# Kernel tuning notes

Hardware: AMD Instinct MI355X
Metric: run time of the kernel (lower is better)

## Reference

```python
"""Hybrid bidirectional encoder trunk (Hymba-style parallel head groups), 4 layers.

Each layer:  x += W_out [ gnorm(PoolMixer) | gnorm(MLA) | gnorm(Hyena) ] ( of W_in rmsnorm(x) )
             x += W_down( silu(dwconv3(gate)) * value ),  [gate|value] = W_up rmsnorm(x)
The same parameter arrays are applied to two request batches:
  x_prompt (BATCH, SEQ, D_MODEL)        -> y_prompt (BATCH, SEQ, D_MODEL)
  x_sample (DEC_BATCH, DEC_SEQ, D_MODEL) -> y_sample (DEC_BATCH, DEC_SEQ, D_MODEL)
All token mixers are bidirectional (no causal masks, centred windows, two-sided filters).
"""
import math
import jax, jax.numpy as jnp
from jax import lax

D_MODEL = 2048
BATCH = 8
SEQ = 2048
DEPTH = 4
DEC_BATCH = 16
DEC_SEQ = 2048

D_MIX = D_MODEL
POOL_DIM = D_MIX // 4
POOL_WINDOWS = (2, 4, 8, 16)
POOL_GROUP = POOL_DIM // len(POOL_WINDOWS)
MLA_HEADS = 8
QK_NOPE = 128
QK_ROPE = 64
QK_HEAD = QK_NOPE + QK_ROPE
V_HEAD = 128
MLA_DIM = MLA_HEADS * V_HEAD
Q_LORA = D_MODEL // 4
KV_LORA = D_MODEL // 8
ROPE_THETA = 10000.0
Q_BLOCK = 128
HY_DIM = D_MIX - POOL_DIM - MLA_DIM
HY_ORDER = 2
N_BANDS = 8
N_POS_FEAT = 1 + 2 * N_BANDS
FILT_HIDDEN = 64
HY_FAST_DECAY = 0.3
HY_SLOW_DECAY = 1.5
HY_DECAY_TARGET = 1e-2
D_FF = 5632
NORM_EPS = 1e-6
D_IN = POOL_DIM + Q_LORA + KV_LORA + QK_ROPE + (HY_ORDER + 1) * HY_DIM


def _rms_norm(x, g):
    xf = x.astype(jnp.float32)
    y = xf * lax.rsqrt(jnp.mean(xf * xf, axis=-1, keepdims=True) + NORM_EPS)
    return (y * g.astype(jnp.float32)).astype(x.dtype)


def _dwconv3(x, w, b):
    xp = jnp.pad(x, ((0, 0), (1, 1), (0, 0)))
    return xp[:, :-2] * w[0] + xp[:, 1:-1] * w[1] + xp[:, 2:] * w[2] + b


def _pool_mixer(u, pool_w, pool_scale):
    B, L, _ = u.shape
    uf = u.astype(jnp.float32)
    csum = jnp.concatenate([jnp.zeros((B, 1, POOL_DIM), jnp.float32), jnp.cumsum(uf, axis=1)], axis=1)
    pos = jnp.arange(L)
    outs = []
    for g, w in enumerate(POOL_WINDOWS):
        half = w // 2
        lo = jnp.maximum(pos - half, 0)
        hi = jnp.minimum(pos + half, L)
        sl = slice(g * POOL_GROUP, (g + 1) * POOL_GROUP)
        cg = csum[..., sl]
        mean = (cg[:, hi] - cg[:, lo]) / (hi - lo).astype(jnp.float32)[:, None]
        pooled = (mean - uf[..., sl]).astype(u.dtype)
        outs.append(pooled @ pool_w[g])
    return jnp.concatenate(outs, axis=-1) * pool_scale


def _rope(x, L):
    freqs = ROPE_THETA ** (-jnp.arange(0, QK_ROPE, 2, dtype=jnp.float32) / QK_ROPE)
    ang = jnp.arange(L, dtype=jnp.float32)[:, None] * freqs[None, :]
    cos = jnp.cos(ang)[None, :, None, :]
    sin = jnp.sin(ang)[None, :, None, :]
    xf = x.astype(jnp.float32)
    x1, x2 = xf[..., :QK_ROPE // 2], xf[..., QK_ROPE // 2:]
    return jnp.concatenate([x1 * cos - x2 * sin, x1 * sin + x2 * cos], axis=-1).astype(x.dtype)


def _mla(c_q, c_kv, k_pe, q_norm_g, w_uq, kv_norm_g, w_ukv, qh_g, kh_g):
    B, L, _ = c_q.shape
    q = (_rms_norm(c_q, q_norm_g) @ w_uq).reshape(B, L, MLA_HEADS, QK_HEAD)
    kv = (_rms_norm(c_kv, kv_norm_g) @ w_ukv).reshape(B, L, MLA_HEADS, QK_NOPE + V_HEAD)
    k_nope, v = kv[..., :QK_NOPE], kv[..., QK_NOPE:]
    k = jnp.concatenate([k_nope, jnp.broadcast_to(k_pe[:, :, None, :], (B, L, MLA_HEADS, QK_ROPE))], axis=-1)
    q = _rms_norm(q, qh_g)
    k = _rms_norm(k, kh_g)
    q = jnp.concatenate([q[..., :QK_NOPE], _rope(q[..., QK_NOPE:], L)], axis=-1)
    k = jnp.concatenate([k[..., :QK_NOPE], _rope(k[..., QK_NOPE:], L)], axis=-1)
    scale = QK_HEAD ** -0.5
    nblk = L // Q_BLOCK
    qb = q.reshape(B, nblk, Q_BLOCK, MLA_HEADS, QK_HEAD).transpose(1, 0, 2, 3, 4)

    def attend(q_blk):
        s = jnp.einsum('bqhd,bkhd->bhqk', q_blk, k, preferred_element_type=jnp.float32) * scale
        p = jax.nn.softmax(s, axis=-1).astype(v.dtype)
        return jnp.einsum('bhqk,bkhd->bqhd', p, v)

    o = lax.map(attend, qb)
    return o.transpose(1, 0, 2, 3, 4).reshape(B, L, MLA_DIM)


def _hyena_filter(L, w1, b1, freq, w2, b2, w3, b3):
    f32 = jnp.float32
    t = jnp.linspace(0.0, 1.0, L, dtype=f32)[:, None]
    w = 2.0 * math.pi * jnp.arange(L, dtype=f32)[:, None] / L
    bands = jnp.linspace(1e-4, N_BANDS - 1, N_BANDS, dtype=f32)[None, :]
    z = jnp.concatenate([t, jnp.cos(bands * w), -jnp.sin(bands * w)], axis=-1)
    fr = freq.astype(f32)
    h = jnp.sin(fr * (z @ w1.astype(f32) + b1.astype(f32)))
    h = jnp.sin(fr * (h @ w2.astype(f32) + b2.astype(f32)))
    h = (h @ w3.astype(f32) + b3.astype(f32)).reshape(L, 2, HY_DIM)
    max_decay = math.log(HY_DECAY_TARGET) / HY_FAST_DECAY
    min_decay = math.log(HY_DECAY_TARGET) / HY_SLOW_DECAY
    deltas = jnp.linspace(min_decay, max_decay, HY_DIM, dtype=f32)
    h = h * jnp.exp(-t * jnp.abs(deltas))[:, None, :]
    return jnp.concatenate([h[:, 0], jnp.zeros((1, HY_DIM), f32), h[:0:-1, 1]], axis=0)


def _hyena(u, conv_w, conv_b, bias, w1, b1, freq, w2, b2, w3, b3):
    B, L, _ = u.shape
    u = _dwconv3(u, conv_w, conv_b)
    x0, x1, v = u[..., :HY_DIM], u[..., HY_DIM:2 * HY_DIM], u[..., 2 * HY_DIM:]
    z = (v * x1).astype(jnp.float32)
    kern = _hyena_filter(L, w1, b1, freq, w2, b2, w3, b3)
    K = jnp.fft.rfft(kern, n=2 * L, axis=0)
    Z = jnp.fft.rfft(z, n=2 * L, axis=1)
    y = jnp.fft.irfft(Z * K[None], n=2 * L, axis=1)[:, :L] + z * bias.astype(jnp.float32)
    return (y * x0.astype(jnp.float32)).astype(u.dtype)


def _layer(x, attn_norm_g, w_in, pool_w, pool_scale, mla_q_norm_g, mla_w_uq, mla_kv_norm_g, mla_w_ukv,
           mla_q_head_norm_g, mla_k_head_norm_g, hy_conv_w, hy_conv_b, hy_filt_w1, hy_filt_b1, hy_filt_freq,
           hy_filt_w2, hy_filt_b2, hy_filt_w3, hy_filt_b3, hy_bias, grp_norm_g, w_out, ffn_norm_g, ffn_w_up,
           ffn_conv_w, ffn_conv_b, ffn_w_down):
    h = _rms_norm(x, attn_norm_g)
    proj = h @ w_in
    o0 = POOL_DIM
    o1 = o0 + Q_LORA
    o2 = o1 + KV_LORA
    o3 = o2 + QK_ROPE
    y_a = _pool_mixer(proj[..., :o0], pool_w, pool_scale)
    y_b = _mla(proj[..., o0:o1], proj[..., o1:o2], proj[..., o2:o3], mla_q_norm_g, mla_w_uq,
               mla_kv_norm_g, mla_w_ukv, mla_q_head_norm_g, mla_k_head_norm_g)
    y_c = _hyena(proj[..., o3:], hy_conv_w, hy_conv_b, hy_bias, hy_filt_w1, hy_filt_b1, hy_filt_freq,
                 hy_filt_w2, hy_filt_b2, hy_filt_w3, hy_filt_b3)
    mixed = jnp.concatenate([
        _rms_norm(y_a, grp_norm_g[:POOL_DIM]),
        _rms_norm(y_b, grp_norm_g[POOL_DIM:POOL_DIM + MLA_DIM]),
        _rms_norm(y_c, grp_norm_g[POOL_DIM + MLA_DIM:]),
    ], axis=-1)
    x = x + (mixed @ w_out).astype(x.dtype)
    h = _rms_norm(x, ffn_norm_g)
    up = h @ ffn_w_up
    gate = _dwconv3(up[..., :D_FF], ffn_conv_w, ffn_conv_b)
    act = jax.nn.silu(gate) * up[..., D_FF:]
    return x + (act @ ffn_w_down).astype(x.dtype)


def setup_inputs(seed: int = 0) -> dict:
    key = jax.random.key(seed)
    k = jax.random.split(key, 32)

    def nrm(i, shape, scale):
        return jax.random.normal(k[i], shape, jnp.float32) * scale

    def gain(i, shape):
        return 1.0 + nrm(i, shape, 0.02)

    L_ = DEPTH
    return {
        'x_prompt': nrm(0, (BATCH, SEQ, D_MODEL), 1.0),
        'x_sample': nrm(1, (DEC_BATCH, DEC_SEQ, D_MODEL), 1.0),
        'attn_norm_g': gain(2, (L_, D_MODEL)),
        'w_in': nrm(3, (L_, D_MODEL, D_IN), D_MODEL ** -0.5),
        'pool_w': nrm(4, (L_, len(POOL_WINDOWS), POOL_GROUP, POOL_GROUP), POOL_GROUP ** -0.5),
        'pool_scale': 1.0 + nrm(5, (L_, POOL_DIM), 0.1),
        'mla_q_norm_g': gain(6, (L_, Q_LORA)),
        'mla_w_uq': nrm(7, (L_, Q_LORA, MLA_HEADS * QK_HEAD), Q_LORA ** -0.5),
        'mla_kv_norm_g': gain(8, (L_, KV_LORA)),
        'mla_w_ukv': nrm(9, (L_, KV_LORA, MLA_HEADS * (QK_NOPE + V_HEAD)), KV_LORA ** -0.5),
        'mla_q_head_norm_g': gain(10, (L_, QK_HEAD)),
        'mla_k_head_norm_g': gain(11, (L_, QK_HEAD)),
        'hy_conv_w': nrm(12, (L_, 3, (HY_ORDER + 1) * HY_DIM), 3 ** -0.5),
        'hy_conv_b': nrm(13, (L_, (HY_ORDER + 1) * HY_DIM), 0.02),
        'hy_filt_w1': nrm(14, (L_, N_POS_FEAT, FILT_HIDDEN), N_POS_FEAT ** -0.5),
        'hy_filt_b1': nrm(15, (L_, FILT_HIDDEN), 0.1),
        'hy_filt_freq': 1.0 + nrm(16, (L_, FILT_HIDDEN), 0.1),
        'hy_filt_w2': nrm(17, (L_, FILT_HIDDEN, FILT_HIDDEN), FILT_HIDDEN ** -0.5),
        'hy_filt_b2': nrm(18, (L_, FILT_HIDDEN), 0.1),
        'hy_filt_w3': nrm(19, (L_, FILT_HIDDEN, 2 * HY_DIM), 0.1 * FILT_HIDDEN ** -0.5),
        'hy_filt_b3': nrm(20, (L_, 2 * HY_DIM), 0.01),
        'hy_bias': nrm(21, (L_, HY_DIM), 0.5),
        'grp_norm_g': gain(22, (L_, D_MIX)),
        'w_out': nrm(23, (L_, D_MIX, D_MODEL), D_MIX ** -0.5),
        'ffn_norm_g': gain(24, (L_, D_MODEL)),
        'ffn_w_up': nrm(25, (L_, D_MODEL, 2 * D_FF), D_MODEL ** -0.5),
        'ffn_conv_w': nrm(26, (L_, 3, D_FF), 3 ** -0.5),
        'ffn_conv_b': nrm(27, (L_, D_FF), 0.02),
        'ffn_w_down': nrm(28, (L_, D_FF, D_MODEL), D_FF ** -0.5),
    }


def reference(x_prompt, x_sample, attn_norm_g, w_in, pool_w, pool_scale, mla_q_norm_g, mla_w_uq,
              mla_kv_norm_g, mla_w_ukv, mla_q_head_norm_g, mla_k_head_norm_g, hy_conv_w, hy_conv_b,
              hy_filt_w1, hy_filt_b1, hy_filt_freq, hy_filt_w2, hy_filt_b2, hy_filt_w3, hy_filt_b3, hy_bias,
              grp_norm_g, w_out, ffn_norm_g, ffn_w_up, ffn_conv_w, ffn_conv_b, ffn_w_down):
    layer_params = (attn_norm_g, w_in, pool_w, pool_scale, mla_q_norm_g, mla_w_uq, mla_kv_norm_g, mla_w_ukv,
                    mla_q_head_norm_g, mla_k_head_norm_g, hy_conv_w, hy_conv_b, hy_filt_w1, hy_filt_b1,
                    hy_filt_freq, hy_filt_w2, hy_filt_b2, hy_filt_w3, hy_filt_b3, hy_bias, grp_norm_g, w_out,
                    ffn_norm_g, ffn_w_up, ffn_conv_w, ffn_conv_b, ffn_w_down)

    def run(x):
        for l in range(DEPTH):
            x = _layer(x, *[p[l] for p in layer_params])
        return x

    y_prompt = run(x_prompt)
    y_sample = run(x_sample)
    return (y_prompt, y_sample)
```

## Files before the change

kernel.hip:

```cpp
#include <hip/hip_runtime.h>
#include <cstdio>
#include <cstdint>
__device__ __forceinline__ int opq(int x) { asm volatile("" : "+v"(x)); return x; }
__device__ __forceinline__ int opq_s(int x) { asm volatile("" : "+s"(x)); return x; }
namespace pg8 {
#define PG8_LAS __attribute__((address_space(3)))
typedef unsigned short bf16_t;
typedef short bf16x8 __attribute__((ext_vector_type(8)));
typedef float f32x4 __attribute__((ext_vector_type(4)));
typedef unsigned u32x4 __attribute__((ext_vector_type(4)));
typedef int i32x4 __attribute__((ext_vector_type(4)));
template <bool I8> struct AccSel { typedef f32x4 T; }; template <> struct AccSel<true> { typedef i32x4 T; };
constexpr int BM = 256, BK = 64, HALF = 128, HTB = HALF * BK * 2  , STAGE_BYTES = 8 * HTB, NXCD = 8, WGM = 8;

__host__ __device__ __forceinline__ int lds_byte(int r, int c) { const int st = (r >> 4) * 2 + (c >> 5), rr = r & 15, cc = c & 31, ob = rr * 64 + cc * 2; return st * 1024 + (ob ^ (((ob >> 9) & 1) << 5)); }
__host__ __device__ __forceinline__ void stage_rc(int b, int& R, int& C) { const int st = b / 1024, sb = b % 1024, swz = sb ^ (((sb >> 9) & 1) << 5); R = (st >> 1) * 16 + swz / 64; C = (st & 1) * 32 + (swz % 64) / 2; }
__host__ __device__ __forceinline__ int perm32(int rho) { const int n = rho >> 4, i = rho & 15; return 8 * (i >> 2) + 4 * n + (i & 3); }

struct Unit { int pm, pn; };
struct Gemm { const bf16_t* A; const bf16_t* Bt; int M, N, K, lda; };

struct StaticOrder {
    int nM, nN, nwg, G, c;
    __host__ __device__ void init(int M, int N, int G_, int c_) { nM = M / BM; nN = N / BM; nwg = nM * nN; G = G_; c = c_; }
    __host__ __device__ bool next(int i, Unit& u) const {
        const long L = (long)i * G + c; if (L >= nwg) return false;
        int wgid = (int)L; { const int q = nwg / NXCD, r = nwg % NXCD, xcd = wgid % NXCD, off = wgid / NXCD; wgid = (xcd < r ? xcd * (q + 1) : r * (q + 1) + (xcd - r) * q) + off; }
        const int nig = WGM * nN, gid = wgid / nig, fm = gid * WGM, gsz = (nM - fm) < WGM ? (nM - fm) : WGM;
        u.pm = fm + ((wgid % nig) % gsz); u.pn = (wgid % nig) / gsz; return true;
    }
    __device__ __forceinline__ void a_ready(const Unit&) const {}
    __device__ __forceinline__ void done(const Unit&) const {}
};

__device__ __forceinline__ unsigned cvt_pk_bf16(float lo, float hi) { unsigned r; asm volatile("v_cvt_pk_bf16_f32 %0, %1, %2" : "=v"(r) : "v"(lo), "v"(hi)); return r; }

__device__ __forceinline__ float dpp_ror1(float v) { return __builtin_bit_cast(float, __builtin_amdgcn_update_dpp(0, __builtin_bit_cast(int, v), 0x121, 0xF, 0xF, false)); }
__device__ __forceinline__ float dpp_ror15(float v) { return __builtin_bit_cast(float, __builtin_amdgcn_update_dpp(0, __builtin_bit_cast(int, v), 0x12F, 0xF, 0xF, false)); }
__device__ __forceinline__ unsigned dpp_swap1(unsigned v) { return (unsigned)__builtin_amdgcn_update_dpp(0, (int)v, 0xB1, 0xF, 0xF, false); }
struct LineOffs { unsigned o0, o1; bool odd; };
__device__ __forceinline__ LineOffs line_offs(unsigned lo, int pitch, int fr) { LineOffs L; L.odd = fr & 1; L.o0 = L.odd ? lo - (unsigned)pitch + 32u : lo; L.o1 = L.odd ? lo + 32u : lo + (unsigned)pitch; return L; }
__device__ __forceinline__ void store_lines(bf16_t* base, const LineOffs& L, u32x4 a, u32x4 b) {
    const u32x4 snd = L.odd ? a : b; u32x4 rcv;
    rcv.x = dpp_swap1(snd.x); rcv.y = dpp_swap1(snd.y); rcv.z = dpp_swap1(snd.z); rcv.w = dpp_swap1(snd.w);
    *(u32x4*)(base + L.o0) = L.odd ? rcv : a;
    *(u32x4*)(base + L.o1) = L.odd ? b : rcv;
}
struct EpiBf16 {
    static constexpr bool PERM = true;
    bf16_t* O; int ldc; const float* rstd; int kvscatter;
    int norm_pn; PG8_LAS float* red; float eps;
    float* ssq_out; int ssq_pn0;
    const float* cscale; int pn_skip_from, pn_skip;
// ... 84 lines not shown
            for (int mm = 0; mm < 2; ++mm) { const int m = 2 * mp + mm; float s = 0.f; u32x4 wv[2];
#pragma unroll
                for (int bj = 0; bj < 2; ++bj) { f32x4 x0, x1; addx(bv[mm][bj], acc[ai][bj][m][0], acc[ai][bj][m][1], x0, x1);
                    wv[bj].x = cvt_pk_bf16(x0[0], x0[1]); wv[bj].y = cvt_pk_bf16(x0[2], x0[3]); wv[bj].z = cvt_pk_bf16(x1[0], x1[1]); wv[bj].w = cvt_pk_bf16(x1[2], x1[3]);
                    s += ((x0[0] * x0[0] + x0[1] * x0[1]) + (x0[2] * x0[2] + x0[3] * x0[3])) + ((x1[0] * x1[0] + x1[1] * x1[1]) + (x1[2] * x1[2] + x1[3] * x1[3])); }
                store_lines(xp + (size_t)((ai * HALF + m * 16) * ldc), L, wv[0], wv[1]);
                s += __shfl_xor(s, 16); s += __shfl_xor(s, 32); if (fq == 0) ssqp[(size_t)(u.pm * BM + wr * 64 + fr + ai * HALF + m * 16) * 32 + u.pn * 4 + wc] = s; }
            asm volatile("" ::: "memory"); }
    }
};
__device__ __forceinline__ float silu_f(float x) { return x * __builtin_amdgcn_rcpf(1.0f + __builtin_amdgcn_exp2f(-1.4426950408889634f * x)); }
struct EpiGate {
    static constexpr bool PERM = true;
    bf16_t* act; int ldact; float* edge; const float* cw; const float* cb; int dff; PG8_LAS float* halo; const float* rstd; const unsigned* wmaxc;
    __device__ __forceinline__ void operator()(f32x4 (&acc)[2][2][4][2], const Unit& u, int wr, int wc, int fr, int fq) const {
        const int lane = fq * 16 + fr; const int colL = wc * 32 + 8 * fq; const int colG = u.pn * HALF + colL;
        f32x4 csc[2][2];
#pragma unroll
        for (int bj = 0; bj < 2; ++bj)
#pragma unroll
            for (int n = 0; n < 2; ++n) { const u32x4 mb = *(const u32x4*)(wmaxc + bj * dff + colG + 4 * n);
                csc[bj][n] = (f32x4){__builtin_bit_cast(float, mb.x), __builtin_bit_cast(float, mb.y), __builtin_bit_cast(float, mb.z), __builtin_bit_cast(float, mb.w)} * (1.0f / 127.0f); }
#pragma unroll
        for (int ai = 0; ai < 2; ++ai)
#pragma unroll
            for (int m = 0; m < 4; ++m) { const float rs = rstd[u.pm * BM + ai * HALF + wr * 64 + m * 16 + fr];
#pragma unroll
                for (int bj = 0; bj < 2; ++bj) { acc[ai][bj][m][0] *= csc[bj][0] * rs; acc[ai][bj][m][1] *= csc[bj][1] * rs; } }
#pragma unroll
        for (int ai = 0; ai < 2; ++ai) { const int q = 2 * ai + wr;
            if (fr == 0) { *(PG8_LAS f32x4*)(halo + (q * 2 + 0) * 128 + colL) = acc[ai][0][0][0]; *(PG8_LAS f32x4*)(halo + (q * 2 + 0) * 128 + colL + 4) = acc[ai][0][0][1]; }
            if (fr == 15) { *(PG8_LAS f32x4*)(halo + (q * 2 + 1) * 128 + colL) = acc[ai][0][3][0]; *(PG8_LAS f32x4*)(halo + (q * 2 + 1) * 128 + colL + 4) = acc[ai][0][3][1]; } }
        asm volatile("s_waitcnt lgkmcnt(0)" ::: "memory"); __builtin_amdgcn_s_barrier(); asm volatile("" ::: "memory");
        bf16_t* actp = act + (size_t)(u.pm * BM) * ldact + colG; const unsigned rlo = (unsigned)((wr * 64 + fr) * ldact);
#pragma unroll
        for (int ai = 0; ai < 2; ++ai) { const int q = 2 * ai + wr;
            typedef unsigned u32x2 __attribute__((ext_vector_type(2)));
            u32x2 pk[4][2];
#pragma unroll
            for (int n = 0; n < 2; ++n) {
                const f32x4 w0 = *(const f32x4*)(cw + colG + 4 * n), w1 = *(const f32x4*)(cw + dff + colG + 4 * n), w2 = *(const f32x4*)(cw + 2 * dff + colG + 4 * n), bb = *(const f32x4*)(cb + colG + 4 * n);
                f32x4 ht = *(PG8_LAS f32x4*)(halo + ((q > 0 ? q - 1 : 0) * 2 + 1) * 128 + colL + 4 * n), hb = *(PG8_LAS f32x4*)(halo + ((q < 3 ? q + 1 : 3) * 2 + 0) * 128 + colL + 4 * n);
                if (q == 0) ht = ht * 0.f; if (q == 3) hb = hb * 0.f;
                f32x4 pre[4];
#pragma unroll
                for (int j = 0; j < 4; ++j) {
                    float g[4], rr[4], rl[4];
#pragma unroll
                    for (int m = 0; m < 4; ++m) { g[m] = acc[ai][0][m][n][j]; rr[m] = dpp_ror1(g[m]); rl[m] = dpp_ror15(g[m]); }
#pragma unroll
                    for (int m = 0; m < 4; ++m) {
                        const float up = (fr > 0) ? rr[m] : (m > 0 ? rr[m > 0 ? m - 1 : 0] : ht[j]);
                        const float dn = (fr < 15) ? rl[m] : (m < 3 ? rl[m < 3 ? m + 1 : 3] : hb[j]);
                        pre[m][j] = w0[j] * up + w1[j] * g[m] + w2[j] * dn + bb[j];
                    }
                }
                if (q == 0 && fr == 0) { float* e = edge + (size_t)((u.pm * 2 + 0) * 3) * dff + colG + 4 * n;
                    *(f32x4*)(e) = acc[ai][0][0][n]; *(f32x4*)(e + dff) = pre[0]; *(f32x4*)(e + 2 * dff) = acc[ai][1][0][n]; }
                if (q == 3 && fr == 15) { float* e = edge + (size_t)((u.pm * 2 + 1) * 3) * dff + colG + 4 * n;
                    *(f32x4*)(e) = acc[ai][0][3][n]; *(f32x4*)(e + dff) = pre[3]; *(f32x4*)(e + 2 * dff) = acc[ai][1][3][n]; }
#pragma unroll
                for (int m = 0; m < 4; ++m) { const f32x4 v = acc[ai][1][m][n];
                    pk[m][n].x = cvt_pk_bf16(silu_f(pre[m][0]) * v[0], silu_f(pre[m][1]) * v[1]); pk[m][n].y = cvt_pk_bf16(silu_f(pre[m][2]) * v[2], silu_f(pre[m][3]) * v[3]); }
            }
#pragma unroll
            for (int m = 0; m < 4; ++m) { u32x4 w; w.x = pk[m][0].x; w.y = pk[m][0].y; w.z = pk[m][1].x; w.w = pk[m][1].y;
                *(u32x4*)(actp + rlo + (unsigned)((ai * HALF + m * 16) * ldact)) = w; }
        }
    }
};

template <class Epi, class Sched, bool I8 = false>
__device__ __forceinline__ void gemm_phase(PG8_LAS unsigned char* lds, const Gemm g, const Sched& S, const Epi& E) {
    typedef typename AccSel<I8>::T acc_t;
    const int tid = opq(threadIdx.x), wid = __builtin_amdgcn_readfirstlane(tid >> 6), lane = tid & 63, wr = wid >> 2, wc = wid & 3, fr = lane & 15, fq = lane >> 4;
    const int K = g.K, nt = K / BK, lda = g.lda;
    unsigned voffA[2], voffB[2];
#pragma unroll
    for (int i = 0; i < 2; ++i) { int R, C; stage_rc(tid * 16 + i * 8192, R, C); const int Rb = Epi::PERM ? (64 * (R >> 5) + perm32(R & 31)) : R;
        voffA[i] = (unsigned)(R * lda + C) * 2u; voffB[i] = (unsigned)(Rb * K + C) * 2u; }
    const size_t kstep = (size_t)(BK * 2);
    const size_t hstepA = (size_t)HALF * lda * 2, hstepB = (size_t)(Epi::PERM ? 32 : HALF) * K * 2;
    const size_t tstepA = 2 * hstepA, tstepB = (size_t)BM * K * 2;
    const unsigned ldsw = (unsigned)wid * 1024u;
    const int aoff = lds_byte(wr * 64 + fr, fq * 8), boff = lds_byte(wc * 32 + fr, fq * 8);
#define PG8_SA(b, h) (((b) * 2 + (h)) * HTB)
#define PG8_SB(b, h) ((4 + (b) * 2 + (h)) * HTB)
#define PG8_STAGE(bufoff, gbase, voff) do { _Pragma("unroll") for (int _i = 0; _i < 2; ++_i) \
        __builtin_amdgcn_global_load_lds((const unsigned*)((const char*)(gbase) + (voff)[_i]), (PG8_LAS unsigned*)(lds + (bufoff) + ldsw + _i * 8192), 16, 0, 0); } while (0)
#define PG8_LDA(dst, b, h) do { _Pragma("unroll") for (int m = 0; m < 4; ++m) _Pragma("unroll") for (int k = 0; k < 2; ++k) dst[m][k] = *(const PG8_LAS bf16x8*)(lds + PG8_SA(b, h) + aoff + m * 2048 + k * 1024); } while (0)
#define PG8_LDB(dst, b, h) do { _Pragma("unroll") for (int n = 0; n < 2; ++n) _Pragma("unroll") for (int k = 0; k < 2; ++k) dst[n][k] = *(const PG8_LAS bf16x8*)(lds + PG8_SB(b, h) + boff + n * 2048 + k * 1024); } while (0)
#define PG8_MMA(ai, bj, At, Bt) do { __builtin_amdgcn_s_setprio(1); _Pragma("unroll") for (int m = 0; m < 4; ++m) _Pragma("unroll") for (int n = 0; n < 2; ++n) _Pragma("unroll") for (int k = 0; k < 2; ++k) { \
        if constexpr (I8) acc[ai][bj][m][n] = __builtin_amdgcn_mfma_i32_16x16x64_i8(__builtin_bit_cast(i32x4, Bt[n][k]), __builtin_bit_cast(i32x4, At[m][k]), acc[ai][bj][m][n], 0, 0, 0); \
        else acc[ai][bj][m][n] = __builtin_amdgcn_mfma_f32_16x16x32_bf16(Bt[n][k], At[m][k], acc[ai][bj][m][n], 0, 0, 0); } __builtin_amdgcn_s_setprio(0); } while (0)
#define PG8_WAIT_V(n) asm volatile("s_waitcnt vmcnt(" #n ")" ::: "memory")
#define PG8_WAIT_L(n) asm volatile("s_waitcnt lgkmcnt(" #n ")" ::: "memory")
#define PG8_BAR __builtin_amdgcn_s_barrier()
#define PG8_SCHED __builtin_amdgcn_sched_barrier(0)
    Unit cur, nxt; int ui = 0;
    if (!S.next(0, cur)) return;
    acc_t acc[2][2][4][2];
{ float zf = 0.f; asm volatile("" : "+v"(zf));
    #pragma unroll
    for (int a = 0; a < 2; ++a)
#pragma unroll
        for (int b = 0; b < 2; ++b)
#pragma unroll
            for (int m = 0; m < 4; ++m)
#pragma unroll
                for (int n = 0; n < 2; ++n) acc[a][b][m][n] = __builtin_bit_cast(acc_t, (f32x4){zf, zf, zf, zf}); }
    bf16x8 At[4][2], B0[2][2], B1[2][2];
    const char* cA = (const char*)g.A + (size_t)cur.pm * tstepA; const char* cB = (const char*)g.Bt + (size_t)cur.pn * tstepB;
    S.a_ready(cur);
    PG8_STAGE(PG8_SB(0, 0), cB, voffB); PG8_STAGE(PG8_SB(0, 1), cB + hstepB, voffB); PG8_STAGE(PG8_SA(0, 0), cA, voffA); PG8_STAGE(PG8_SA(0, 1), cA + hstepA, voffA);
    if (wr == 1) PG8_BAR;
    PG8_WAIT_V(2); PG8_BAR;
    PG8_STAGE(PG8_SB(1, 0), cB + kstep, voffB); PG8_STAGE(PG8_SA(1, 0), cA + kstep, voffA); PG8_STAGE(PG8_SB(1, 1), cB + hstepB + kstep, voffB);
    PG8_WAIT_V(6); PG8_BAR;
    for (;;) {
        const bool has_next = S.next(ui + 1, nxt);
        const char* nA = has_next ? (const char*)g.A + (size_t)nxt.pm * tstepA : cA; const char* nB = has_next ? (const char*)g.Bt + (size_t)nxt.pn * tstepB : cB;
#pragma unroll 1
        for (int t = 0; t < nt; t += 2) {
            const bool last = (t == nt - 2);
            const char* a1 = cA + (size_t)(t + 1) * kstep;
            const char* a2 = last ? nA : cA + (size_t)(t + 2) * kstep; const char* b2 = last ? nB : cB + (size_t)(t + 2) * kstep;
            const char* a3 = a2 + kstep; const char* b3 = b2 + kstep;
            if (last && has_next) S.a_ready(nxt);
            PG8_LDB(B0, 0, 0); PG8_LDB(B1, 0, 1); PG8_SCHED; PG8_LDA(At, 0, 0); PG8_STAGE(PG8_SA(1, 1), a1 + hstepA, voffA);
            PG8_WAIT_V(8); PG8_WAIT_L(0); PG8_BAR; PG8_MMA(0, 0, At, B0); PG8_MMA(0, 1, At, B1); PG8_BAR; PG8_SCHED;
            PG8_LDA(At, 0, 1); PG8_STAGE(PG8_SB(0, 0), b2, voffB); PG8_STAGE(PG8_SB(0, 1), b2 + hstepB, voffB); PG8_STAGE(PG8_SA(0, 0), a2, voffA);
            PG8_WAIT_V(8); PG8_WAIT_L(0); PG8_BAR; PG8_MMA(1, 0, At, B0); PG8_MMA(1, 1, At, B1); PG8_BAR; PG8_SCHED;
            PG8_LDB(B0, 1, 0); PG8_LDB(B1, 1, 1); PG8_SCHED; PG8_LDA(At, 1, 0); PG8_STAGE(PG8_SA(0, 1), a2 + hstepA, voffA);
            PG8_WAIT_V(8); PG8_WAIT_L(0); PG8_BAR; PG8_MMA(0, 0, At, B0); PG8_MMA(0, 1, At, B1); PG8_BAR; PG8_SCHED;
            PG8_LDA(At, 1, 1); PG8_STAGE(PG8_SB(1, 0), b3, voffB); PG8_STAGE(PG8_SB(1, 1), b3 + hstepB, voffB); PG8_STAGE(PG8_SA(1, 0), a3, voffA);
            PG8_WAIT_V(8); PG8_WAIT_L(0); PG8_BAR; PG8_MMA(1, 0, At, B0); PG8_MMA(1, 1, At, B1); PG8_BAR; PG8_SCHED;
        }
        if (wr == 0) PG8_BAR;
        if constexpr (I8) { f32x4 accf[2][2][4][2];
#pragma unroll
            for (int a = 0; a < 2; ++a)
#pragma unroll
                for (int b = 0; b < 2; ++b)
#pragma unroll
                    for (int m = 0; m < 4; ++m)
#pragma unroll
                        for (int n = 0; n < 2; ++n) accf[a][b][m][n] = __builtin_convertvector(acc[a][b][m][n], f32x4);
            E(accf, cur, wr, wc, fr, fq); }
        else E(acc, cur, wr, wc, fr, fq);
        S.done(cur);
        if (!has_next) break;
{ float zf = 0.f; asm volatile("" : "+v"(zf));
        #pragma unroll
        for (int a = 0; a < 2; ++a)
#pragma unroll
            for (int b = 0; b < 2; ++b)
#pragma unroll
                for (int m = 0; m < 4; ++m)
#pragma unroll
                    for (int n = 0; n < 2; ++n) acc[a][b][m][n] = __builtin_bit_cast(acc_t, (f32x4){zf, zf, zf, zf}); }
// ... 727 lines not shown
    for (int i = 0; i < 8; ++i) { const float x = bflo(w[i]), y = bfhi(w[i]); s += x * x + y * y; }
    const float rstd = 1.0f / sqrtf(wave_sum(s) * (1.f / 1024.f) + EPS);
#pragma unroll
    for (int i = 0; i < 8; ++i) w[i] = pk2(bflo(w[i]) * rstd, bfhi(w[i]) * rstd);
    a.x = w[0]; a.y = w[1]; a.z = w[2]; a.w = w[3]; b.x = w[4]; b.y = w[5]; b.z = w[6]; b.w = w[7]; p[0] = a; p[1] = b;
}

#define DEFPTRS() unsigned char* ws = args.ws + (size_t)(unsigned)opq_s(0); \
    bf16* BtIn = (bf16*)(ws + WS_BTIN); bf16* BtUq = (bf16*)(ws + WS_BTUQ); bf16* BtKv = (bf16*)(ws + WS_BTKV); bf16* BtOut = (bf16*)(ws + WS_BTOUT); bf16* BtUp = (bf16*)(ws + WS_BTUP); bf16* BtDn = (bf16*)(ws + WS_BTDN); \
    bf16* RF = (bf16*)(ws + WS_RF); bf16* Hb = (bf16*)(ws + WS_H); bf16* PROJ = (bf16*)(ws + WS_PROJ); bf16* Qb = (bf16*)(ws + WS_Q); bf16* KVb = (bf16*)(ws + WS_KV); \
    bf16* ZT = (bf16*)(ws + WS_ZT); bf16* X0 = (bf16*)(ws + WS_X0); bf16* YC = (bf16*)(ws + WS_YC); float* EDGE = (float*)(ws + WS_EDGE); float* ROPE = (float*)(ws + WS_ROPE); float* SSQP = (float*)(ws + WS_SSQP); float* RSTD = (float*)(ws + WS_RSTD); bf16* XB2 = (bf16*)(ws + WS_XB2); unsigned char* XQ = (unsigned char*)(ws + WS_XQ); float* SSQCQ = (float*)(ws + WS_SSQCQ); unsigned char* BtInQ = (unsigned char*)(ws + WS_BTINQ); float* CSIN = (float*)(ws + WS_CSIN); float* RSTDQ = (float*)(ws + WS_RSTDQ); unsigned char* BtUpQ = (unsigned char*)(ws + WS_BTUP); bf16* ACT = (bf16*)(ws + WS_ACT); \
    bf16* XA = (bf16*)args.out; \
    (void)BtIn; (void)BtUq; (void)BtKv; (void)BtOut; (void)BtUp; (void)BtDn; (void)RF; (void)Hb; (void)PROJ; (void)Qb; (void)KVb; (void)ZT; (void)X0; (void)YC; (void)EDGE; (void)ROPE; (void)SSQP; (void)RSTD; (void)XB2; (void)XQ; (void)SSQCQ; (void)BtInQ; (void)CSIN; (void)RSTDQ; (void)BtUpQ; (void)ACT; (void)XA
__global__ void __launch_bounds__(NWAVES * 64, 2) fwd(Args args) {
    extern __shared__ __attribute__((aligned(16))) unsigned char lds_raw[];
    Frame F;
    F.lds = (LAS unsigned char*)lds_raw;
    F.tid = threadIdx.x; F.lane = F.tid & 63; F.wave = __builtin_amdgcn_readfirstlane(F.tid >> 6);
    F.G = gridDim.x; { const int bx = blockIdx.x; F.vcu = (F.G % 8 == 0) ? (bx % 8) * (F.G / 8) + bx / 8 : bx; F.bx = bx; } F.G0 = F.G; F.vcu0 = F.vcu; F.bx0 = F.bx;
    volatile LAS unsigned* MISC = (volatile LAS unsigned*)(F.lds + MISC_OFF);
    if (F.tid < 64) MISC[F.tid] = 0u;
    __syncthreads();
    unsigned* ctl = (unsigned*)(args.ws + WS_CTL);
    const int lo = args.ph_lo, hi = args.ph_hi;
    XcdBarrier bar; bar.bar = ctl + CW_BAR; bar.x = 0; bar.st = MISC + 8;
    if (hi - lo > 1) bar = xcd_barrier_post(ctl + CW_BAR, MISC + 8);
    float* out = args.out;

#pragma unroll 1
    for (int layer = 0; layer < DEPTH; ++layer) {
        const int pb = layer * NPH;
        if (pb + NPH <= lo || pb >= hi) continue;
#define IN(k) (lo <= pb + (k) && pb + (k) < hi)
#define ENTER() DEFPTRS(); F.G = opq_s(F.G0); F.vcu = opq_s(F.vcu0); F.bx = opq_s(F.bx0); F.tid = opq(threadIdx.x); F.lane = F.tid & 63; F.wave = __builtin_amdgcn_readfirstlane(F.tid >> 6); const int gw = F.vcu * NWAVES + F.wave, NGW = F.G * NWAVES, wg = F.vcu; const size_t gtid = (size_t)wg * 512 + F.tid, gthreads = (size_t)F.G * 512; (void)gw; (void)NGW; (void)wg; (void)gtid; (void)gthreads; const bool row_xl = (F.G % 8 == 0) && ((M / 8) % F.G == 0); const int row_step = row_xl ? F.G : NGW, row_iters = row_xl ? (M / 8) / F.G : (M + NGW - 1 - gw) / NGW, row_first = row_xl ? (F.bx & 7) * (M / 8) + (F.bx >> 3) * NWAVES + F.wave : gw; (void)row_step; (void)row_iters; (void)row_first
#define SEAM(k) do { if (pb + (k) + 1 < hi) xcd_barrier(bar); } while (0)
#define ROW_LOOP(mvar) for (int rk_ = 0, mvar = row_first; rk_ < row_iters; ++rk_, mvar += row_step)

        if (IN(0)) { ENTER();
            const float* win = args.in[I_WIN] + (size_t)layer * DM * DIN; const float* g1 = args.in[I_ANG] + layer * DM;
            for (int it = wg; it < 256; it += F.G) {
                if (it < 128) poolfold_item(F, win, args.in[I_PW] + (size_t)layer * 4 * 128 * 128, args.in[I_PS] + (size_t)layer * 512, g1, BtIn, it >> 5, it & 31);
                else filter_item(F, args.in[I_FW1] + (size_t)layer * 17 * 64, args.in[I_FB1] + layer * 64, args.in[I_FFR] + layer * 64, args.in[I_FW2] + (size_t)layer * 64 * 64, args.in[I_FB2] + layer * 64,
                                 args.in[I_FW3] + (size_t)layer * 64 * 1024, args.in[I_FB3] + layer * 1024, args.in[I_HBIAS] + layer * 512, RF, it - 128);
            }
            constexpr int T_IN = 19 * 16, T_UQ = 12 * 4, T_KV = 16 * 2, T_OUT = 16 * 16, T_UP = 88 * 16, T_DN = 16 * 44, T_ALL = T_IN + T_UQ + T_KV + T_OUT + T_UP + T_DN;
            for (int it = wg; it < T_ALL; it += F.G) {
                int r = it; CvtTile d;
                if (r < T_IN) { const int nt = r >> 4, kt = r & 15, n0 = 512 + 128 * nt; d = CvtTile{win, g1, BtIn, DIN, DM, n0, 128 * kt, DIN, {n0, n0 + 32, n0 + 64, n0 + 96}}; }
                else if ((r -= T_IN) < T_UQ) { const int nt = r >> 2, kt = r & 3, n0 = 128 * nt; d = CvtTile{args.in[I_WUQ] + (size_t)layer * 512 * NQ, args.in[I_QNG] + layer * 512, BtUq, NQ, 512, n0, 128 * kt, NQ, {n0, n0 + 32, n0 + 64, n0 + 96}}; }
                else if ((r -= T_UQ) < T_KV) { const int nt = r >> 1, kt = r & 1, n0 = 128 * nt;
                    d = CvtTile{args.in[I_WUKV] + (size_t)layer * 256 * 2048, args.in[I_KVNG] + layer * 256, BtKv, 2048, 256, n0, 128 * kt, 2048, {n0, n0 + 32, n0 + 64, n0 + 96}}; }
                else if ((r -= T_KV) < T_OUT) { const int nt = r >> 4, kt = r & 15, n0 = 128 * nt; d = CvtTile{args.in[I_WOUT] + (size_t)layer * DM * DM, args.in[I_GNG] + layer * DM, BtOut, DM, DM, n0, 128 * kt, DM, {n0, n0 + 32, n0 + 64, n0 + 96}}; }
                else if ((r -= T_OUT) < T_UP) { const int nt = r >> 4, kt = r & 15;
                    absmax_tile(F, args.in[I_WUP] + (size_t)layer * DM * NUP, args.in[I_FNG] + layer * DM, NUP, 128 * nt, 128 * kt, ctl + CW_WMAXC + layer * NUP); continue; }
                else { r -= T_UP; const int nt = r / 44, kt = r % 44, n0 = 128 * nt; d = CvtTile{args.in[I_WDN] + (size_t)layer * DFF * DM, nullptr, BtDn, DM, DFF, n0, 128 * kt, DM, {n0, n0 + 32, n0 + 64, n0 + 96}}; }
                cvt_tile(F, d);
            }
            { unsigned zz = 0u; asm volatile("" : "+v"(zz)); v4u z = {zz, zz, zz, zz};
              for (size_t i = gtid; i < (size_t)(DINP - DIN) * DM / 8; i += gthreads) *(v4u*)(BtIn + (size_t)DIN * DM + i * 8) = z;
}
            if (layer == 0) for (size_t i = gtid; i < (size_t)SEQ * 32; i += gthreads) { const int pos = (int)(i >> 5), ri = (int)(i & 31);
                const float freq = exp2f(-(float)ri * (13.287712379549449f / 32.0f)); float sn, cs; sincosf((float)pos * freq, &sn, &cs); ROPE[pos * 64 + ri] = cs; ROPE[pos * 64 + 32 + ri] = sn; }
            if (layer == 0) { ROW_LOOP(m) xb_row(m < MP ? args.in[I_XP] + (size_t)m * DM : args.in[I_XS] + (size_t)(m - MP) * DM, XA + (size_t)m * DM, RSTD + m, XQ + (size_t)m * DM, RSTDQ + m, F.lane); }
            else rstd_from_partials(SSQP, RSTD, gtid, gthreads);
            xcd_barrier(bar);
            for (int r = gw; r < NINQ; r += NGW) q8_row(BtIn + (size_t)(r < 512 ? r : r + 1024) * DM, BtInQ + (size_t)r * DM, 1.0f, CSIN + r, F.lane);
            if (layer > 0) ROW_LOOP(m) q8_row(XA + (size_t)m * DM, XQ + (size_t)m * DM, RSTD[m], RSTDQ + m, F.lane);
            SEAM(0);
        }
        if (IN(1)) { ENTER();
            { pg8::Gemm g{(const bf16*)XQ, (const bf16*)BtInQ, M, NINQ, DM / 2, DM / 2}; pg8::StaticOrder S; S.init(M, NINQ, F.G, F.bx);
              pg8::EpiBf16 E{PROJ, DINP, RSTDQ, 0, -1, nullptr, 0.f, nullptr, 0, CSIN, 2, 4};
              pg8::gemm_phase<pg8::EpiBf16, pg8::StaticOrder, true>(F.lds, g, S, E); }
            { pg8::Gemm g{XA, BtIn + (size_t)512 * DM, M, 1024, DM, DM}; pg8::StaticOrder S; S.init(M, 1024, F.G, F.bx);
              pg8::EpiBf16 E{PROJ + 512, DINP, RSTD, 0, O_CKV / 256 - 2, (LAS float*)(F.lds + HALO_OFF), EPS, SSQCQ, O_CQ / 256 - 2, nullptr, 1 << 30, 0};
              pg8::gemm_phase<pg8::EpiBf16, pg8::StaticOrder>(F.lds, g, S, E); }
            SEAM(1);
        }
        if (IN(2)) { ENTER();
            { pg8::Gemm g{PROJ + O_CQ, BtUq, M, NQ, 512, DINP}; pg8::StaticOrder S; S.init(M, NQ, F.G, F.bx); pg8::EpiBf16 E{Qb, NQ, nullptr, 0, -1, nullptr, 0.f, nullptr, 0, nullptr, 1 << 30, 0};
              pg8::gemm_phase<pg8::EpiBf16, pg8::StaticOrder>(F.lds, g, S, E); }
            { pg8::Gemm g{PROJ + O_CKV, BtKv, M, 2048, 256, DINP}; pg8::StaticOrder S; S.init(M, 2048, F.G, F.bx); pg8::EpiBf16 E{KVb, NKVP, nullptr, 1, -1, nullptr, 0.f, nullptr, 0, nullptr, 1 << 30, 0};
              pg8::gemm_phase<pg8::EpiBf16, pg8::StaticOrder>(F.lds, g, S, E); }
            const float* hcw = args.in[I_HCW] + (size_t)layer * 3 * 1536; const float* hcb = args.in[I_HCB] + layer * 1536;
            for (int it = wg; it < 2 * NSEQ * 64; it += F.G) {
                if (it < NSEQ * 64) hyprep_item(F, PROJ, hcw, hcb, ZT, X0, it >> 6, it & 63);
                else pool_item(F, PROJ, Hb, (it - NSEQ * 64) >> 6, it & 63);
            }
            SEAM(2);
        }
        if (IN(3)) { ENTER();
            const int odd = __builtin_amdgcn_readfirstlane(opq((F.bx >> 3) & 1));
            const float* qhg = args.in[I_QHG] + layer * 192; const float* khg = args.in[I_KHG] + layer * 192;
            if (!odd) { for (int u = wg; u < 2 * HYC; u += F.G) hy::conv_unit(F.lds, ZT, RF, YC, u >> 1, u & 1); }
            { PrepGains PG; { const int sub = F.lane & 7;
#pragma unroll
                for (int i = 0; i < 3; ++i) { load8(qhg + 64 * i + 8 * sub, PG.q[i]); load8(khg + 64 * i + 8 * sub, PG.k[i]); } }
              for (int m = gw; m < M; m += NGW) prep_row(PROJ, Qb, KVb, PG, ROPE, m, F.lane); }
            if (odd) { __syncthreads(); for (int u = wg; u < 2 * HYC; u += F.G) hy::conv_unit(F.lds, ZT, RF, YC, u >> 1, u & 1); }
            SEAM(3);
        }
        if (IN(4)) { ENTER();
            float gqm, gkm; { const float* qhg = args.in[I_QHG] + layer * 192; const float* khg = args.in[I_KHG] + layer * 192;
                gqm = fmaxf(fmaxf(fabsf(qhg[F.lane]), fabsf(qhg[64 + F.lane])), fabsf(qhg[128 + F.lane])); gkm = fmaxf(fmaxf(fabsf(khg[F.lane]), fabsf(khg[64 + F.lane])), fabsf(khg[128 + F.lane]));
#pragma unroll
                for (int o = 1; o < 64; o <<= 1) { gqm = fmaxf(gqm, __shfl_xor(gqm, o)); gkm = fmaxf(gkm, __shfl_xor(gkm, o)); } }
            const float Mnat = 13.856406460551018f * gqm * gkm;
            const bool sm_fast = __builtin_amdgcn_readfirstlane((Mnat <= 40.0f) ? 1 : 0) != 0;
            const float negMC = __builtin_bit_cast(float, __builtin_amdgcn_readfirstlane(__builtin_bit_cast(int, -Mnat * 1.4426950408889634f)));
            for (int i = 0; i * F.G < NSEQ * NH * 8; ++i) {
                int p, qb; const int c = F.bx;
                if (F.G == 256) { p = i * 32 + (c & 7) * 4 + (c >> 6); qb = (c >> 3) & 7; } else { const int Lq = i * F.G + c; p = Lq >> 3; qb = Lq & 7; }
                if (p < NSEQ * NH) { const int b = p >> 3, h = p & 7;
                    const bf16* qp = Qb + (size_t)(b * SEQ + qb * 256) * NQ + h * 192; const bf16* kp = KVb + (size_t)(b * SEQ) * NKVP + h * KVHS; bf16* op = Hb + (size_t)(b * SEQ + qb * 256) * DM + 512 + h * 128;
                    const float* sq = SSQCQ + (size_t)(b * SEQ + qb * 256) * 8; const float* qgp = args.in[I_QHG] + layer * 192; const float* rp0 = ROPE + (size_t)(qb * 256) * 64;
                    if (sm_fast) at::attn_unit<true>(negMC, qp, kp, kp + 192, op, SEQ, (char*)lds_raw, sq, qgp, rp0);
                    else at::attn_unit<false>(0.f, qp, kp, kp + 192, op, SEQ, (char*)lds_raw, sq, qgp, rp0); }
            }
            for (int it = wg; it < NSEQ * 64; it += F.G) hyfin_item(F, YC, X0, Hb, it >> 6, it & 63);
            SEAM(4);
        }
        if (IN(5)) { ENTER();
            ROW_LOOP(m) attn_norm_row(Hb, m, F.lane);
            SEAM(5);
        }
        if (IN(6)) { ENTER();
            pg8::Gemm g{Hb, BtOut, M, DM, DM, DM}; pg8::StaticOrder S; S.init(M, DM, F.G, F.bx);
            pg8::EpiResid16 E{XA, XB2, out, DM, SSQP, 0};
            pg8::gemm_phase<pg8::EpiResid16, pg8::StaticOrder>(F.lds, g, S, E);
            SEAM(6);
        }
        if (IN(7)) { ENTER();
            const unsigned* wmaxc = ctl + CW_WMAXC + layer * NUP;
            const int p7odd = __builtin_amdgcn_readfirstlane(opq((F.bx >> 3) & 1));
            if (p7odd) { ROW_LOOP(m) xq_row(XB2 + (size_t)m * DM, XQ + (size_t)m * DM, SSQP + (size_t)m * 32, RSTD + m, 1.0f, F.lane); __syncthreads(); }
            for (int it = wg; it < 88 * 16; it += F.G) { const int nt = it >> 4, kt = it & 15; const int nv = (nt < 44) ? nt : nt - 44;
                cvtq_tile(F, args.in[I_WUP] + (size_t)layer * DM * NUP, args.in[I_FNG] + layer * DM, NUP, DM, BtUpQ, 128 * nt, 128 * kt, 256 * nv + ((nt < 44) ? 0 : 32), wmaxc); }
            if (!p7odd) { ROW_LOOP(m) xq_row(XB2 + (size_t)m * DM, XQ + (size_t)m * DM, SSQP + (size_t)m * 32, RSTD + m, 1.0f, F.lane); }
            SEAM(7);
        }
        if (IN(8)) { ENTER();
            pg8::Gemm g{(const bf16*)XQ, (const bf16*)BtUpQ, M, NUP, DM / 2, DM / 2}; pg8::StaticOrder S; S.init(M, NUP, F.G, F.bx);
            pg8::EpiGate E{ACT, DFF, EDGE, args.in[I_FCW] + (size_t)layer * 3 * DFF, args.in[I_FCB] + layer * DFF, DFF, (LAS float*)(F.lds + HALO_OFF), RSTD, ctl + CW_WMAXC + layer * NUP};
            pg8::gemm_phase<pg8::EpiGate, pg8::StaticOrder, true>(F.lds, g, S, E);
            SEAM(8);
        }
        if (IN(9)) { ENTER();
            const float* fcw = args.in[I_FCW] + (size_t)layer * 3 * DFF;
            for (unsigned i = (unsigned)gtid; i < (unsigned)((M / 256) * 2 * (DFF / 4)); i += (unsigned)gthreads) {
                const unsigned ri = i / (unsigned)(DFF / 4), c4 = (i % (unsigned)(DFF / 4)) * 4u, pm = ri >> 1, e = ri & 1u;
                const float* eb = EDGE + (ri * 3u) * (unsigned)DFF + c4;
                f32x4 pre = *(const f32x4*)(eb + DFF); const f32x4 v = *(const f32x4*)(eb + 2 * DFF);
                if (e == 0u && (pm & 7u) != 0u) { const f32x4 gp = *(const f32x4*)(EDGE + (((pm - 1u) * 2u + 1u) * 3u) * (unsigned)DFF + c4); pre += *(const f32x4*)(fcw + c4) * gp; }
                if (e == 1u && (pm & 7u) != 7u) { const f32x4 gn = *(const f32x4*)(EDGE + (((pm + 1u) * 2u + 0u) * 3u) * (unsigned)DFF + c4); pre += *(const f32x4*)(fcw + 2 * DFF + c4) * gn; }
                v2u o; o.x = pk2(pg8::silu_f(pre.x) * v.x, pg8::silu_f(pre.y) * v.y); o.y = pk2(pg8::silu_f(pre.z) * v.z, pg8::silu_f(pre.w) * v.w);
                *(v2u*)(ACT + (pm * 256u + (e ? 255u : 0u)) * (unsigned)DFF + c4) = o;
            }
            SEAM(9);
        }
        if (IN(10)) { ENTER();
            pg8::Gemm g{ACT, BtDn, M, DM, DFF, DFF}; pg8::StaticOrder S; S.init(M, DM, F.G, F.bx);
            pg8::EpiResid16 E{XB2, XA, out, DM, SSQP, (layer + 1 < DEPTH) ? 0 : 1};
            pg8::gemm_phase<pg8::EpiResid16, pg8::StaticOrder>(F.lds, g, S, E);
            SEAM(10);
        }
#undef IN
#undef ENTER
#undef SEAM
#undef ROW_LOOP
    }
}

extern "C" void kernel_launch(void* const* d_in, const int* in_sizes, int n_in, void* d_out, int out_size, void* d_ws, size_t ws_size, hipStream_t stream) {
    static int grid = 0;
    if (grid == 0) {
        if (n_in != N_IN || out_size != M * DM || ws_size < WS_END) { fprintf(stderr, "kernel_launch: unexpected shapes (n_in %d, out %d, ws %zu, need %zu)\n", n_in, out_size, ws_size, (size_t)WS_END); grid = -1; return; }
        int dev = 0, cus = 0;
        if (hipGetDevice(&dev) != hipSuccess || hipDeviceGetAttribute(&cus, hipDeviceAttributeMultiprocessorCount, dev) != hipSuccess) { grid = -1; return; }
        if (hipFuncSetAttribute((const void*)fwd, hipFuncAttributeMaxDynamicSharedMemorySize, LDS_BYTES) != hipSuccess) { fprintf(stderr, "kernel_launch: hipFuncSetAttribute failed\n"); grid = -1; return; }
        int per_cu = 0;
        if (hipOccupancyMaxActiveBlocksPerMultiprocessor(&per_cu, (const void*)fwd, NWAVES * 64, LDS_BYTES) != hipSuccess || per_cu < 1) fprintf(stderr, "kernel_launch: occupancy query reports %d\n", per_cu);
        (void)hipGetLastError();
        grid = cus;
    }
    if (grid < 0) return;
    (void)hipMemsetAsync((char*)d_ws + WS_CTL, 0, CTL_BYTES, stream);
    Args a{};
    for (int i = 0; i < N_IN; ++i) a.in[i] = (const float*)d_in[i];
    a.out = (float*)d_out; a.ws = (unsigned char*)d_ws;
#if MK_ONE_LAUNCH
    a.ph_lo = 0; a.ph_hi = DEPTH * NPH;
    hipLaunchKernelGGL(fwd, dim3(grid), dim3(NWAVES * 64), LDS_BYTES, stream, a);
#else
    for (int p = 0; p < DEPTH * NPH; ++p) { a.ph_lo = p; a.ph_hi = p + 1; hipLaunchKernelGGL(fwd, dim3(grid), dim3(NWAVES * 64), LDS_BYTES, stream, a); }
#endif
    const hipError_t le = hipPeekAtLastError();
    if (le != hipSuccess) fprintf(stderr, "kernel_launch: launch failed: %s\n", hipGetErrorName(le));
}
```

Measured before the change: 16.40 ms.

## Store FFN activations in tiled 2x32 block layout for down-projection GEMM

```diff
diff --git a/kernel.hip b/kernel.hip
--- a/kernel.hip
+++ b/kernel.hip
@@ -18,7 +18,7 @@
 __host__ __device__ __forceinline__ int perm32(int rho) { const int n = rho >> 4, i = rho & 15; return 8 * (i >> 2) + 4 * n + (i & 3); }
 
 struct Unit { int pm, pn; };
-struct Gemm { const bf16_t* A; const bf16_t* Bt; int M, N, K, lda; };
+struct Gemm { const bf16_t* A; const bf16_t* Bt; int M, N, K, lda; int a_tiled; };
 
 struct StaticOrder {
     int nM, nN, nwg, G, c;
@@ -169,7 +169,7 @@
             if (fr == 0) { *(PG8_LAS f32x4*)(halo + (q * 2 + 0) * 128 + colL) = acc[ai][0][0][0]; *(PG8_LAS f32x4*)(halo + (q * 2 + 0) * 128 + colL + 4) = acc[ai][0][0][1]; }
             if (fr == 15) { *(PG8_LAS f32x4*)(halo + (q * 2 + 1) * 128 + colL) = acc[ai][0][3][0]; *(PG8_LAS f32x4*)(halo + (q * 2 + 1) * 128 + colL + 4) = acc[ai][0][3][1]; } }
         asm volatile("s_waitcnt lgkmcnt(0)" ::: "memory"); __builtin_amdgcn_s_barrier(); asm volatile("" ::: "memory");
-        bf16_t* actp = act + (size_t)(u.pm * BM) * ldact + colG; const unsigned rlo = (unsigned)((wr * 64 + fr) * ldact);
+        const unsigned nbl = (unsigned)(ldact >> 5); bf16_t* actp = act + (size_t)(u.pm * (BM / 2)) * nbl * 64; const unsigned rlo = ((unsigned)(wr * 32 + (fr >> 1)) * nbl + (unsigned)(4 * u.pn + wc)) * 64u + (unsigned)((fr & 1) * 32 + 8 * fq);
 #pragma unroll
         for (int ai = 0; ai < 2; ++ai) { const int q = 2 * ai + wr;
             typedef unsigned u32x2 __attribute__((ext_vector_type(2)));
@@ -202,7 +202,7 @@
             }
 #pragma unroll
             for (int m = 0; m < 4; ++m) { u32x4 w; w.x = pk[m][0].x; w.y = pk[m][0].y; w.z = pk[m][1].x; w.w = pk[m][1].y;
-                *(u32x4*)(actp + rlo + (unsigned)((ai * HALF + m * 16) * ldact)) = w; }
+                *(u32x4*)(actp + rlo + (unsigned)(ai * 64 + m * 8) * nbl * 64u) = w; }
         }
     }
 };
@@ -215,8 +215,8 @@
     unsigned voffA[2], voffB[2];
 #pragma unroll
     for (int i = 0; i < 2; ++i) { int R, C; stage_rc(tid * 16 + i * 8192, R, C); const int Rb = Epi::PERM ? (64 * (R >> 5) + perm32(R & 31)) : R;
-        voffA[i] = (unsigned)(R * lda + C) * 2u; voffB[i] = (unsigned)(Rb * K + C) * 2u; }
-    const size_t kstep = (size_t)(BK * 2);
+        voffA[i] = g.a_tiled ? (unsigned)(((R >> 1) * (lda >> 5) + (C >> 5)) * 128 + (R & 1) * 64 + (C & 31) * 2) : (unsigned)(R * lda + C) * 2u; voffB[i] = (unsigned)(Rb * K + C) * 2u; }
+    const size_t kstepB = (size_t)(BK * 2), kstepA = g.a_tiled ? (size_t)(BK * 4) : kstepB;
     const size_t hstepA = (size_t)HALF * lda * 2, hstepB = (size_t)(Epi::PERM ? 32 : HALF) * K * 2;
     const size_t tstepA = 2 * hstepA, tstepB = (size_t)BM * K * 2;
     const unsigned ldsw = (unsigned)wid * 1024u;
@@ -252,7 +252,7 @@
     PG8_STAGE(PG8_SB(0, 0), cB, voffB); PG8_STAGE(PG8_SB(0, 1), cB + hstepB, voffB); PG8_STAGE(PG8_SA(0, 0), cA, voffA); PG8_STAGE(PG8_SA(0, 1), cA + hstepA, voffA);
     if (wr == 1) PG8_BAR;
     PG8_WAIT_V(2); PG8_BAR;
-    PG8_STAGE(PG8_SB(1, 0), cB + kstep, voffB); PG8_STAGE(PG8_SA(1, 0), cA + kstep, voffA); PG8_STAGE(PG8_SB(1, 1), cB + hstepB + kstep, voffB);
+    PG8_STAGE(PG8_SB(1, 0), cB + kstepB, voffB); PG8_STAGE(PG8_SA(1, 0), cA + kstepA, voffA); PG8_STAGE(PG8_SB(1, 1), cB + hstepB + kstepB, voffB);
     PG8_WAIT_V(6); PG8_BAR;
     for (;;) {
         const bool has_next = S.next(ui + 1, nxt);
@@ -260,9 +260,9 @@
 #pragma unroll 1
         for (int t = 0; t < nt; t += 2) {
             const bool last = (t == nt - 2);
-            const char* a1 = cA + (size_t)(t + 1) * kstep;
-            const char* a2 = last ? nA : cA + (size_t)(t + 2) * kstep; const char* b2 = last ? nB : cB + (size_t)(t + 2) * kstep;
-            const char* a3 = a2 + kstep; const char* b3 = b2 + kstep;
+            const char* a1 = cA + (size_t)(t + 1) * kstepA;
+            const char* a2 = last ? nA : cA + (size_t)(t + 2) * kstepA; const char* b2 = last ? nB : cB + (size_t)(t + 2) * kstepB;
+            const char* a3 = a2 + kstepA; const char* b3 = b2 + kstepB;
             if (last && has_next) S.a_ready(nxt);
             PG8_LDB(B0, 0, 0); PG8_LDB(B1, 0, 1); PG8_SCHED; PG8_LDA(At, 0, 0); PG8_STAGE(PG8_SA(1, 1), a1 + hstepA, voffA);
             PG8_WAIT_V(8); PG8_WAIT_L(0); PG8_BAR; PG8_MMA(0, 0, At, B0); PG8_MMA(0, 1, At, B1); PG8_BAR; PG8_SCHED;
@@ -1056,9 +1056,8 @@
         const int pb = layer * NPH;
         if (pb + NPH <= lo || pb >= hi) continue;
 #define IN(k) (lo <= pb + (k) && pb + (k) < hi)
-#define ENTER() DEFPTRS(); F.G = opq_s(F.G0); F.vcu = opq_s(F.vcu0); F.bx = opq_s(F.bx0); F.tid = opq(threadIdx.x); F.lane = F.tid & 63; F.wave = __builtin_amdgcn_readfirstlane(F.tid >> 6); const int gw = F.vcu * NWAVES + F.wave, NGW = F.G * NWAVES, wg = F.vcu; const size_t gtid = (size_t)wg * 512 + F.tid, gthreads = (size_t)F.G * 512; (void)gw; (void)NGW; (void)wg; (void)gtid; (void)gthreads; const bool row_xl = (F.G % 8 == 0) && ((M / 8) % F.G == 0); const int row_step = row_xl ? F.G : NGW, row_iters = row_xl ? (M / 8) / F.G : (M + NGW - 1 - gw) / NGW, row_first = row_xl ? (F.bx & 7) * (M / 8) + (F.bx >> 3) * NWAVES + F.wave : gw; (void)row_step; (void)row_iters; (void)row_first
+#define ENTER() DEFPTRS(); F.G = opq_s(F.G0); F.vcu = opq_s(F.vcu0); F.bx = opq_s(F.bx0); F.tid = opq(threadIdx.x); F.lane = F.tid & 63; F.wave = __builtin_amdgcn_readfirstlane(F.tid >> 6); const int gw = F.vcu * NWAVES + F.wave, NGW = F.G * NWAVES, wg = F.vcu; const size_t gtid = (size_t)wg * 512 + F.tid, gthreads = (size_t)F.G * 512; (void)gw; (void)NGW; (void)wg; (void)gtid; (void)gthreads
 #define SEAM(k) do { if (pb + (k) + 1 < hi) xcd_barrier(bar); } while (0)
-#define ROW_LOOP(mvar) for (int rk_ = 0, mvar = row_first; rk_ < row_iters; ++rk_, mvar += row_step)
 
         if (IN(0)) { ENTER();
             const float* win = args.in[I_WIN] + (size_t)layer * DM * DIN; const float* g1 = args.in[I_ANG] + layer * DM;
@@ -1085,11 +1084,11 @@
 }
             if (layer == 0) for (size_t i = gtid; i < (size_t)SEQ * 32; i += gthreads) { const int pos = (int)(i >> 5), ri = (int)(i & 31);
                 const float freq = exp2f(-(float)ri * (13.287712379549449f / 32.0f)); float sn, cs; sincosf((float)pos * freq, &sn, &cs); ROPE[pos * 64 + ri] = cs; ROPE[pos * 64 + 32 + ri] = sn; }
-            if (layer == 0) { ROW_LOOP(m) xb_row(m < MP ? args.in[I_XP] + (size_t)m * DM : args.in[I_XS] + (size_t)(m - MP) * DM, XA + (size_t)m * DM, RSTD + m, XQ + (size_t)m * DM, RSTDQ + m, F.lane); }
+            if (layer == 0) { for (int m = gw; m < M; m += NGW) xb_row(m < MP ? args.in[I_XP] + (size_t)m * DM : args.in[I_XS] + (size_t)(m - MP) * DM, XA + (size_t)m * DM, RSTD + m, XQ + (size_t)m * DM, RSTDQ + m, F.lane); }
             else rstd_from_partials(SSQP, RSTD, gtid, gthreads);
             xcd_barrier(bar);
             for (int r = gw; r < NINQ; r += NGW) q8_row(BtIn + (size_t)(r < 512 ? r : r + 1024) * DM, BtInQ + (size_t)r * DM, 1.0f, CSIN + r, F.lane);
-            if (layer > 0) ROW_LOOP(m) q8_row(XA + (size_t)m * DM, XQ + (size_t)m * DM, RSTD[m], RSTDQ + m, F.lane);
+            if (layer > 0) for (int m = gw; m < M; m += NGW) q8_row(XA + (size_t)m * DM, XQ + (size_t)m * DM, RSTD[m], RSTDQ + m, F.lane);
             SEAM(0);
         }
         if (IN(1)) { ENTER();
@@ -1145,7 +1144,7 @@
             SEAM(4);
         }
         if (IN(5)) { ENTER();
-            ROW_LOOP(m) attn_norm_row(Hb, m, F.lane);
+            for (int m = gw; m < M; m += NGW) attn_norm_row(Hb, m, F.lane);
             SEAM(5);
         }
         if (IN(6)) { ENTER();
@@ -1157,10 +1156,10 @@
         if (IN(7)) { ENTER();
             const unsigned* wmaxc = ctl + CW_WMAXC + layer * NUP;
             const int p7odd = __builtin_amdgcn_readfirstlane(opq((F.bx >> 3) & 1));
-            if (p7odd) { ROW_LOOP(m) xq_row(XB2 + (size_t)m * DM, XQ + (size_t)m * DM, SSQP + (size_t)m * 32, RSTD + m, 1.0f, F.lane); __syncthreads(); }
+            if (p7odd) { for (int m = gw; m < M; m += NGW) xq_row(XB2 + (size_t)m * DM, XQ + (size_t)m * DM, SSQP + (size_t)m * 32, RSTD + m, 1.0f, F.lane); __syncthreads(); }
             for (int it = wg; it < 88 * 16; it += F.G) { const int nt = it >> 4, kt = it & 15; const int nv = (nt < 44) ? nt : nt - 44;
                 cvtq_tile(F, args.in[I_WUP] + (size_t)layer * DM * NUP, args.in[I_FNG] + layer * DM, NUP, DM, BtUpQ, 128 * nt, 128 * kt, 256 * nv + ((nt < 44) ? 0 : 32), wmaxc); }
-            if (!p7odd) { ROW_LOOP(m) xq_row(XB2 + (size_t)m * DM, XQ + (size_t)m * DM, SSQP + (size_t)m * 32, RSTD + m, 1.0f, F.lane); }
+            if (!p7odd) { for (int m = gw; m < M; m += NGW) xq_row(XB2 + (size_t)m * DM, XQ + (size_t)m * DM, SSQP + (size_t)m * 32, RSTD + m, 1.0f, F.lane); }
             SEAM(7);
         }
         if (IN(8)) { ENTER();
@@ -1178,12 +1177,13 @@
                 if (e == 0u && (pm & 7u) != 0u) { const f32x4 gp = *(const f32x4*)(EDGE + (((pm - 1u) * 2u + 1u) * 3u) * (unsigned)DFF + c4); pre += *(const f32x4*)(fcw + c4) * gp; }
                 if (e == 1u && (pm & 7u) != 7u) { const f32x4 gn = *(const f32x4*)(EDGE + (((pm + 1u) * 2u + 0u) * 3u) * (unsigned)DFF + c4); pre += *(const f32x4*)(fcw + 2 * DFF + c4) * gn; }
                 v2u o; o.x = pk2(pg8::silu_f(pre.x) * v.x, pg8::silu_f(pre.y) * v.y); o.y = pk2(pg8::silu_f(pre.z) * v.z, pg8::silu_f(pre.w) * v.w);
-                *(v2u*)(ACT + (pm * 256u + (e ? 255u : 0u)) * (unsigned)DFF + c4) = o;
+                { const unsigned row = pm * 256u + (e ? 255u : 0u);
+                  *(v2u*)(ACT + ((size_t)(row >> 1) * (DFF / 32) + (c4 >> 5)) * 64 + (row & 1u) * 32u + (c4 & 31u)) = o; }
             }
             SEAM(9);
         }
         if (IN(10)) { ENTER();
-            pg8::Gemm g{ACT, BtDn, M, DM, DFF, DFF}; pg8::StaticOrder S; S.init(M, DM, F.G, F.bx);
+            pg8::Gemm g{ACT, BtDn, M, DM, DFF, DFF, 1}; pg8::StaticOrder S; S.init(M, DM, F.G, F.bx);
             pg8::EpiResid16 E{XB2, XA, out, DM, SSQP, (layer + 1 < DEPTH) ? 0 : 1};
             pg8::gemm_phase<pg8::EpiResid16, pg8::StaticOrder>(F.lds, g, S, E);
             SEAM(10);
@@ -1191,7 +1191,6 @@
 #undef IN
 #undef ENTER
 #undef SEAM
-#undef ROW_LOOP
     }
 }
 
```

Result: no change. 16.36 ms (-0.3%).
